# Kernel optimization log

Hardware: AMD Instinct MI355X
Metric: run time of the kernel (lower is better)

The kernel has to match this reference:

```python
import jax
import jax.numpy as jnp
from jax import lax

D_MODEL = 1024
BATCH = 16
SEQ = 256
DEPTH = 2
DEC_BATCH = 2
DEC_SEQ = 2048
PAST_LEN = 256

GRID_W = 64
HEAD_DIM = 64
NA_HEADS = 6
NA_WIN_ROWS = 8
NA_WIN_COLS = 16
ML_HEADS = 4
ML_CHUNK = 64
GQA_HEADS = 6
GQA_KV_HEADS = 2
Q_BLOCK = 128
ROPE_THETA = 10000.0
N_EXPERTS = 16
EC_CAPACITY = 2
EXPERT_HIDDEN = 2816
NORM_EPS = 1e-6
NA_W = NA_HEADS * HEAD_DIM
ML_W = ML_HEADS * HEAD_DIM
GQA_W = GQA_HEADS * HEAD_DIM
GQA_KV_W = GQA_KV_HEADS * HEAD_DIM
MIX_W = NA_W + ML_W + GQA_W
N_GATES = 4 * ML_HEADS
PROJ_SIZES = (NA_W, NA_W, NA_W, ML_W, ML_W, ML_W, ML_W, N_GATES, GQA_W, GQA_KV_W, GQA_KV_W)
PROJ_W = 3 * NA_W + 4 * ML_W + N_GATES + GQA_W + 2 * GQA_KV_W
DEEPNORM_ALPHA = (2 * DEPTH) ** 0.25
DEEPNORM_BETA = (8 * DEPTH) ** -0.25
ATTN_SCALE = HEAD_DIM ** -0.5
F32 = jnp.float32


def layer_norm(x, g, b):
    xf = x.astype(F32)
    mu = jnp.mean(xf, -1, keepdims=True)
    var = jnp.mean(jnp.square(xf - mu), -1, keepdims=True)
    return ((xf - mu) * lax.rsqrt(var + NORM_EPS) * g + b).astype(x.dtype)


def rms_norm(x, g):
    xf = x.astype(F32)
    return (xf * lax.rsqrt(jnp.mean(xf * xf, -1, keepdims=True) + NORM_EPS) * g).astype(x.dtype)


def adaln_modulation(cond, ada_w, ada_b):
    m = jax.nn.silu(cond) @ ada_w + ada_b
    return jnp.split(m, 6, axis=-1)


def modulate(x, shift, scale):
    return x * (1.0 + scale[:, None, :]) + shift[:, None, :]


def heads(a):
    return a.reshape(*a.shape[:-1], a.shape[-1] // HEAD_DIM, HEAD_DIM)


def split_projection(z):
    parts, start = [], 0
    for size in PROJ_SIZES:
        parts.append(z[..., start:start + size])
        start += size
    return parts


def axial_rope(n_tokens):
    t = jnp.arange(n_tokens)
    row = (t // GRID_W).astype(F32)
    col = (t % GRID_W).astype(F32)
    half = HEAD_DIM // 2
    inv = ROPE_THETA ** (-jnp.arange(0, half, 2, dtype=F32) / half)
    ang_r = row[:, None] * inv
    ang_c = col[:, None] * inv
    ang = jnp.concatenate([ang_r, ang_r, ang_c, ang_c], -1)
    return jnp.cos(ang), jnp.sin(ang)


def rotate_half(x):
    x1, x2 = jnp.split(x, 2, -1)
    return jnp.concatenate([-x2, x1], -1)


def apply_axial_rope(x, cos, sin):
    xf = x.astype(F32)
    xr, xc = jnp.split(xf, 2, -1)
    rot = jnp.concatenate([rotate_half(xr), rotate_half(xc)], -1)
    return (xf * cos[:, None, :] + rot * sin[:, None, :]).astype(x.dtype)


def dense_attention(q, k, v):
    B, S, Hq, d = q.shape
    Hk = k.shape[2]
    qg = q.reshape(B, S, Hk, Hq // Hk, d)
    s = jnp.einsum('bqhgd,bkhd->bhgqk', qg, k).astype(F32) * ATTN_SCALE
    p = jax.nn.softmax(s, -1).astype(v.dtype)
    o = jnp.einsum('bhgqk,bkhd->bqhgd', p, v)
    return o.reshape(B, S, Hq * d)


def neighbourhood_attention(q, k, v, rpb, ctx_k, ctx_v):
    B, L, H, d = q.shape
    rows = L // GRID_W
    kr = min(NA_WIN_ROWS, rows)
    kc = NA_WIN_COLS
    r = jnp.arange(rows)
    row_start = jnp.clip(r - kr // 2, 0, rows - kr)
    row_idx = row_start[:, None] + jnp.arange(kr)
    cq = jnp.arange(GRID_W)
    col_start = jnp.clip(cq - kc // 2, 0, GRID_W - kc)
    ck = jnp.arange(GRID_W)
    in_win = (ck[None, :] >= col_start[:, None]) & (ck[None, :] < col_start[:, None] + kc)
    dr = row_idx - r[:, None]
    dc = jnp.clip(ck[None, :] - cq[:, None], -(kc - 1), kc - 1)
    bias = rpb[:, dr[:, None, :, None] + NA_WIN_ROWS - 1, dc[None, :, None, :] + NA_WIN_COLS - 1]
    bias = jnp.transpose(bias, (1, 2, 0, 3, 4)).astype(F32)
    qg = q.reshape(B, rows, GRID_W, H, d)
    kg = k.reshape(B, rows, GRID_W, H, d)[:, row_idx]
    vg = v.reshape(B, rows, GRID_W, H, d)[:, row_idx]
    s_loc = jnp.einsum('brwhd,brjkhd->brwhjk', qg, kg).astype(F32) * ATTN_SCALE + bias[None]
    s_loc = jnp.where(in_win[None, None, :, None, None, :], s_loc, -jnp.inf)
    s_ctx = jnp.einsum('brwhd,bphd->brwhp', qg, ctx_k).astype(F32) * ATTN_SCALE
    n_loc = kr * GRID_W
    s = jnp.concatenate([s_loc.reshape(B, rows, GRID_W, H, n_loc), s_ctx], -1)
    p = jax.nn.softmax(s, -1).astype(v.dtype)
    p_loc = p[..., :n_loc].reshape(B, rows, GRID_W, H, kr, GRID_W)
    p_ctx = p[..., n_loc:]
    o = jnp.einsum('brwhjk,brjkhd->brwhd', p_loc, vg) + jnp.einsum('brwhp,bphd->brwhd', p_ctx, ctx_v)
    return o.reshape(B, L, H * d)


def gqa_latent(q, k, v, ctx_k, ctx_v):
    B, L, Hq, d = q.shape
    Hk = k.shape[2]
    keys = jnp.concatenate([ctx_k, k], 1)
    vals = jnp.concatenate([ctx_v, v], 1)
    qb = q.reshape(B, L // Q_BLOCK, Q_BLOCK, Hk, Hq // Hk, d).transpose(1, 0, 2, 3, 4, 5)

    def block(qi):
        s = jnp.einsum('bqhgd,bkhd->bhgqk', qi, keys).astype(F32) * ATTN_SCALE
        p = jax.nn.softmax(s, -1).astype(vals.dtype)
        return jnp.einsum('bhgqk,bkhd->bqhgd', p, vals)

    o = lax.map(block, qb)
    return o.transpose(1, 0, 2, 3, 4, 5).reshape(B, L, Hq * d)


def mlstm_chunked(q, k, v, log_i, log_f, c0, n0, m0):
    B, H, L, d = q.shape
    T = ML_CHUNK
    nc = L // T

    def to_chunks(a):
        return jnp.moveaxis(a.reshape(B, H, nc, T, *a.shape[3:]), 2, 0)

    xs = tuple(to_chunks(a) for a in (q, k, v, log_i, log_f))
    causal = jnp.tril(jnp.ones((T, T), bool))

    def step(carry, inp):
        c, n, m = carry
        qc, kc, vc, ic, fc = inp
        b = jnp.cumsum(fc, -1)
        dmat = b[..., :, None] - b[..., None, :] + ic[..., None, :]
        dmat = jnp.where(causal, dmat, -jnp.inf)
        m_inter = b + m[..., None]
        m_j = jnp.maximum(m_inter, jnp.max(dmat, -1))
        w = jnp.exp(dmat - m_j[..., None])
        decay = jnp.exp(m_inter - m_j)
        qk = jnp.einsum('bhjd,bhsd->bhjs', qc, kc) * w
        num = decay[..., None] * jnp.einsum('bhjk,bhkv->bhjv', qc, c) + jnp.einsum('bhjs,bhsv->bhjv', qk, vc)
        den = decay * jnp.einsum('bhjk,bhk->bhj', qc, n) + jnp.sum(qk, -1)
        h = num / jnp.maximum(jnp.abs(den), jnp.exp(-m_j))[..., None]
        b_last = b[..., -1]
        g = b_last[..., None] - b + ic
        m_new = jnp.maximum(b_last + m, jnp.max(g, -1))
        ws = jnp.exp(g - m_new[..., None])
        d_last = jnp.exp(b_last + m - m_new)
        c_new = d_last[..., None, None] * c + jnp.einsum('bhs,bhsk,bhsv->bhkv', ws, kc, vc)
        n_new = d_last[..., None] * n + jnp.einsum('bhs,bhsk->bhk', ws, kc)
        return (c_new, n_new, m_new), h

    (c, n, m), h = lax.scan(step, (c0, n0, m0), xs)
    h = jnp.moveaxis(h, 0, 2).reshape(B, H, L, d)
    return h, c, n, m


def mlstm_mix(ml, norm_g, c0, n0, m0):
    q, k, v, o, g = ml
    gi_f, gf_f, gi_b, gf_b = [jnp.swapaxes(a, 1, 2) for a in jnp.split(g.astype(F32), 4, -1)]
    c0, n0, m0 = c0.astype(F32), n0.astype(F32), m0.astype(F32)
    h_f, cf, nf, mf = mlstm_chunked(q, k, v, gi_f, jax.nn.log_sigmoid(gf_f), c0[:, 0], n0[:, 0], m0[:, 0])
    flip = lambda a: jnp.flip(a, 2)
    h_b, cb, nb, mb = mlstm_chunked(flip(q), flip(k), flip(v), flip(gi_b), jax.nn.log_sigmoid(flip(gf_b)),
                                    c0[:, 1], n0[:, 1], m0[:, 1])
    h = h_f + flip(h_b)
    mu = jnp.mean(h, -1, keepdims=True)
    var = jnp.mean(jnp.square(h - mu), -1, keepdims=True)
    h = (h - mu) * lax.rsqrt(var + NORM_EPS)
    B, H, L, d = h.shape
    h = jnp.swapaxes(h, 1, 2).reshape(B, L, H * d) * norm_g
    out = (h * jax.nn.sigmoid(o.astype(F32))).astype(o.dtype)
    return out, (jnp.stack([cf, cb], 1), jnp.stack([nf, nb], 1), jnp.stack([mf, mb], 1))


def mixer_inputs(h, w_in, b_gate, qk_norm_g):
    z = h @ w_in
    na_q, na_k, na_v, ml_q, ml_k, ml_v, ml_o, ml_g, gq_q, gq_k, gq_v = split_projection(z)
    to_bhld = lambda a: jnp.swapaxes(heads(a), 1, 2).astype(F32)
    na = (heads(na_q), heads(na_k), heads(na_v))
    ml = (to_bhld(ml_q), to_bhld(ml_k) * ATTN_SCALE, to_bhld(ml_v), ml_o, ml_g + b_gate)
    gq = (rms_norm(heads(gq_q), qk_norm_g[0]), rms_norm(heads(gq_k), qk_norm_g[1]), heads(gq_v))
    return na, ml, gq


def context_mixers(h, w_in, b_gate, qk_norm_g, ml_norm_g):
    na, ml, gq = mixer_inputs(h, w_in, b_gate, qk_norm_g)
    B = h.shape[0]
    zc = jnp.zeros((B, 2, ML_HEADS, HEAD_DIM, HEAD_DIM), F32)
    zn = jnp.zeros((B, 2, ML_HEADS, HEAD_DIM), F32)
    zm = jnp.zeros((B, 2, ML_HEADS), F32)
    out_a = dense_attention(*na)
    out_b, (sc, sn, sm) = mlstm_mix(ml, ml_norm_g, zc, zn, zm)
    out_c = dense_attention(*gq)
    mixed = jnp.concatenate([out_a, out_b, out_c], -1)
    return mixed, (na[1], na[2], gq[1], gq[2], sc, sn, sm)


def latent_mixers(h, w_in, b_gate, qk_norm_g, ml_norm_g, rpb, ck_a, cv_a, ck_c, cv_c, sc, sn, sm):
    na, ml, gq = mixer_inputs(h, w_in, b_gate, qk_norm_g)
    out_a = neighbourhood_attention(na[0], na[1], na[2], rpb, ck_a, cv_a)
    out_b, _ = mlstm_mix(ml, ml_norm_g, sc, sn, sm)
    cos, sin = axial_rope(h.shape[1])
    out_c = gqa_latent(apply_axial_rope(gq[0], cos, sin), apply_axial_rope(gq[1], cos, sin), gq[2], ck_c, cv_c)
    return jnp.concatenate([out_a, out_b, out_c], -1)


def expert_choice_ffn(x, router_w, w_gate, w_up, w_down):
    n = x.shape[0]
    cap = EC_CAPACITY * n // N_EXPERTS
    aff = jax.nn.softmax((x @ router_w).astype(F32), -1)
    g, idx = lax.top_k(aff.T, cap)
    xe = x[idx]
    hid = jax.nn.silu(jnp.einsum('ecd,edf->ecf', xe, w_gate)) * jnp.einsum('ecd,edf->ecf', xe, w_up)
# ... rest of the reference not shown
```

## Files before the change

### kernel.hip

```cpp
#ifndef EMU
#include <hip/hip_runtime.h>
#define DEV __device__ __forceinline__
#else
#define DEV static inline __attribute__((always_inline))
#endif
#include <stdint.h>
#include <stddef.h>

#ifndef CFG_D
#define CFG_D 1024
#define CFG_BATCH 16
#define CFG_SEQ 256
#define CFG_DEC_BATCH 2
#define CFG_DEC_SEQ 2048
#define CFG_PAST 256
#define CFG_EH 2816
#endif
constexpr int D = CFG_D, BATCH = CFG_BATCH, SEQ = CFG_SEQ, DEC_BATCH = CFG_DEC_BATCH, DEC_SEQ = CFG_DEC_SEQ, PAST = CFG_PAST, EH = CFG_EH;
constexpr int DEPTH = 2, HD = 64, NAH = 6, MLH = 4, GQH = 6, GQKV = 2, NEXP = 16, GRIDW = 64;
constexpr int NP = BATCH * SEQ, NS = DEC_BATCH * DEC_SEQ, NT = NP + NS, NCOND = 1 + DEC_BATCH;
constexpr int PROJ_W = 2832, MIXW = 1024;
constexpr int CAP_P = SEQ / 8, CAP_S = DEC_SEQ / 8, SLOTS = BATCH * CAP_P + DEC_BATCH * CAP_S;
constexpr int ROWS = DEC_SEQ / GRIDW, KR = ROWS < 8 ? ROWS : 8, KC = 16;
constexpr int NCH_P = SEQ / 64, NCH_S = DEC_SEQ / 64;
// ... 413 lines not shown
    }
    __syncthreads();
    for (int kt = 0; kt < nk; kt += 2) {
        const bool t2 = kt + 2 < nk;
        gloadA((kt + 1) * 64, true, 0);
        compute2(0, 0, [&](int g) { if (g & 1) gloadB1((kt + 2) * 64, t2, b0, g >> 1); else lstoreB1(1, b1, g >> 1); });
        lstoreA(1, 0);
        gloadA((kt + 1) * 64, true, 1);
        compute2(0, 2, [&](int g) { if (g & 1) gloadB1((kt + 2) * 64, t2, b0, 4 + (g >> 1)); else lstoreB1(1, b1, 4 + (g >> 1)); });
        lstoreA(1, 1);
        __syncthreads();
        gloadA((kt + 2) * 64, t2, 0);
        compute2(1, 0, [&](int g) { if (g & 1) gloadB1((kt + 3) * 64, t2, b1, g >> 1); else lstoreB1(0, b0, g >> 1); });
        lstoreA(0, 0);
        gloadA((kt + 2) * 64, t2, 1);
        compute2(1, 2, [&](int g) { if (g & 1) gloadB1((kt + 3) * 64, t2, b1, 4 + (g >> 1)); else lstoreB1(0, b0, 4 + (g >> 1)); });
        lstoreA(0, 1);
        __syncthreads();
    }
    }
    if (VAR & 32) { float t = 0.f; for (int i = 0; i < NTW; ++i) t += acc[i][0][0] + acc[i][1][5]; if (t == 123.456f) *(float*)smem = t; }
    else epi(acc);
}

DEV void phase_ada(const Params& p, char* smem) {
    const int tid = get_tid();
    float* siluS = (float*)smem;
    float* red = (float*)(smem + NCOND * D * 4);
    for (int i = tid; i < NCOND * D; i += 512) {
        const int cnd = i / D, k = i % D;
        const float c = cnd == 0 ? p.in[I_CCTX][k] : p.in[I_C][(cnd - 1) * D + k];
        siluS[i] = c * frcp(1.f + fexp(-c));
    }
    __syncthreads();
    constexpr int CPL = 6 * D / 32, NCHUNK = DEPTH * CPL, KG = D / 16;
    float* mods = (float*)(p.ws + WS_MODS);
    const int col = tid & 31, kg = tid >> 5;
    for (int u = blockIdx.x; u < NCHUNK; u += gridDim.x) {
        const int l = u / CPL, c0 = (u % CPL) * 32;
        const float* W = p.in[I_ADAW] + (size_t)l * D * 6 * D + c0 + col;
        float acc[NCOND];
#pragma unroll
        for (int c = 0; c < NCOND; ++c) acc[c] = 0.f;
#pragma unroll 8
        for (int k = kg * KG; k < kg * KG + KG; ++k) {
            const float w = W[(size_t)k * 6 * D];
#pragma unroll
            for (int c = 0; c < NCOND; ++c) acc[c] += siluS[c * D + k] * w;
        }
#pragma unroll
        for (int c = 0; c < NCOND; ++c) red[(kg * NCOND + c) * 32 + col] = acc[c];
        __syncthreads();
        if (tid < 32 * NCOND) {
            const int c = tid >> 5, cc = tid & 31;
            float s = 0.f;
            for (int g = 0; g < 16; ++g) s += red[(g * NCOND + c) * 32 + cc];
            mods[((size_t)l * NCOND + c) * 6 * D + c0 + cc] = s + p.in[I_ADAB][(size_t)l * 6 * D + c0 + cc];
        }
        __syncthreads();
    }
    const int gtid = blockIdx.x * 512 + tid, gsz = gridDim.x * 512;
    float* rope = (float*)(p.ws + WS_ROPE);
    for (int i = gtid; i < 64 * 16; i += gsz) {
        const int pos = i >> 4, fi = i & 15;
        const float inv = fexp2(-(float)(2 * fi) * (13.287712379549449f / 32.f));
        const float ang = (float)pos * inv;
#ifdef EMU
        rope[2 * i] = cosf(ang); rope[2 * i + 1] = sinf(ang);
#else
        rope[2 * i] = __cosf(ang); rope[2 * i + 1] = __sinf(ang);
#endif
    }
    constexpr int NNA = DEC_BATCH * DEPTH * PAST * NAH * HD, NGQ = DEC_BATCH * DEPTH * PAST * GQKV * HD;
    bf16_t* cnak = (bf16_t*)(p.ws + WS_CNAK); bf16_t* cnav = (bf16_t*)(p.ws + WS_CNAV);
    bf16_t* cgqk = (bf16_t*)(p.ws + WS_CGQK); bf16_t* cgqv = (bf16_t*)(p.ws + WS_CGQV);
    for (int i = gtid; i < NNA; i += gsz) { cnak[i] = f2bf(p.in[I_CNAK][i]); cnav[i] = f2bf(p.in[I_CNAV][i]); }
    for (int i = gtid; i < NGQ; i += gsz) { cgqk[i] = f2bf(p.in[I_CGQK][i]); cgqv[i] = f2bf(p.in[I_CGQV][i]); }
}

constexpr int EPL = D / 64;
constexpr int W16ROW = 20;
template <int MODE>
DEV void phase_rows(const Params& p, char* smem, int l) {
    const int tid = get_tid(), lane = tid & 63, wave = tid >> 6;
    float* W16 = (float*)smem;
    const bool need_w = (MODE == 1) || (l < DEPTH);
    if (need_w) {
        for (int i = tid; i < D * 4; i += 512) {
            const int k = i >> 2, q = i & 3;
            const float* src = (MODE == 1) ? p.in[I_RW] + ((size_t)l * D + k) * 16 + q * 4 : p.in[I_WIN] + ((size_t)l * D + k) * PROJ_W + 2176 + q * 4;
            *(f4v*)(W16 + k * W16ROW + q * 4) = *(const f4v*)src;
        }
    }
    __syncthreads();
    const float* mods = (const float*)(p.ws + WS_MODS);
    auto load_row = [&](int t, float (&vr)[EPL], int& ms) {
        const float* rp = (MODE == 1) ? (const float*)(p.ws + WS_U) + (size_t)t * D
                        : (l == 0) ? (t < NP ? p.in[I_XP] + (size_t)t * D : p.in[I_XS] + (size_t)(t - NP) * D) : (const float*)(p.ws + WS_X1) + (size_t)t * D;
#pragma unroll
        for (int j = 0; j < EPL; ++j) vr[j] = rp[lane + 64 * j];
        if (MODE == 0 && l > 0) ms = lane < 16 ? ((const int*)(p.ws + WS_TOKSLOT))[(size_t)t * 16 + lane] : -1;
    };
    const int tstride = gridDim.x * 8;
    float vr[EPL]; int ms = -1;
    {
        const int t0 = blockIdx.x * 8 + wave;
        if (t0 < NT) load_row(t0, vr, ms);
    }
    for (int t = blockIdx.x * 8 + wave; t < NT; t += tstride) {
        const int cnd = tok_cond(t);
        float vn[EPL]; int msn = -1;
#pragma unroll
        for (int j = 0; j < EPL; ++j) vn[j] = 0.f;
        if (t + tstride < NT) load_row(t + tstride, vn, msn);
        float v[EPL];
        if (MODE == 0 && l > 0) {
            const float* g2 = mods + ((size_t)(l - 1) * NCOND + cnd) * 6 * D + 5 * D;
            float f[EPL], gv[EPL];
#pragma unroll
            for (int j = 0; j < EPL; ++j) { f[j] = 0.f; gv[j] = g2[lane + 64 * j]; }
            const int myslot = ms;
            unsigned vm = (unsigned)__ballot(myslot >= 0);
            while (vm) {
                const int e = __builtin_ctz(vm); vm &= vm - 1u;
                const int slot = __shfl(myslot, e);
                const bf16_t* yr = (const bf16_t*)(p.ws + WS_YE) + ((size_t)e * SLOTS + slot) * D;
#pragma unroll
                for (int j = 0; j < EPL; ++j) f[j] += bf2f(yr[lane + 64 * j]);
            }
#pragma unroll
            for (int j = 0; j < EPL; ++j) v[j] = ALPHA * vr[j] + gv[j] * f[j];
        } else {
#pragma unroll
            for (int j = 0; j < EPL; ++j) v[j] = vr[j];
        }
#pragma unroll
        for (int j = 0; j < EPL; ++j) vr[j] = vn[j];
        ms = msn;
        if (!(MODE == 0 && l == 0)) {
            const int li = (MODE == 0) ? (l - 1) * 2 + 1 : l * 2;
            const float* lg = p.in[I_LNG] + (size_t)li * D; const float* lb = p.in[I_LNB] + (size_t)li * D;
            float g[EPL], bb[EPL];
#pragma unroll
            for (int j = 0; j < EPL; ++j) { g[j] = lg[lane + 64 * j]; bb[j] = lb[lane + 64 * j]; }
            float s = 0.f;
#pragma unroll
            for (int j = 0; j < EPL; ++j) s += v[j];
            const float mu = wave_sum(s) * (1.f / D);
            float q = 0.f;
#pragma unroll
            for (int j = 0; j < EPL; ++j) { const float dlt = v[j] - mu; q += dlt * dlt; }
            const float rstd = frsqrt(wave_sum(q) * (1.f / D) + EPS);
            float* dst = (MODE == 1) ? (float*)(p.ws + WS_X1) + (size_t)t * D
                       : (l == DEPTH) ? (t < NP ? p.out + O_YP + (size_t)t * D : p.out + O_YS + (size_t)(t - NP) * D) : (float*)(p.ws + WS_XBUF) + (size_t)t * D;
#pragma unroll
            for (int j = 0; j < EPL; ++j) { v[j] = (v[j] - mu) * rstd * g[j] + bb[j]; dst[lane + 64 * j] = v[j]; }
        }
        if (MODE == 1 || l < DEPTH) {
            const float* sh = mods + ((size_t)l * NCOND + cnd) * 6 * D + (MODE == 1 ? 3 * D : 0); const float* sc = sh + D;
            bf16_t* hb = (bf16_t*)(p.ws + (MODE == 1 ? WS_H2 : WS_HMOD)) + (size_t)t * D;
            {
                float s1[EPL], s0[EPL];
#pragma unroll
                for (int j = 0; j < EPL; ++j) { s1[j] = sc[lane + 64 * j]; s0[j] = sh[lane + 64 * j]; }
#pragma unroll
                for (int j = 0; j < EPL; ++j) { v[j] = v[j] * (1.f + s1[j]) + s0[j]; hb[lane + 64 * j] = f2bf(v[j]); }
            }
            CFENCE();
            float a16[16];
#pragma unroll
            for (int e = 0; e < 16; ++e) a16[e] = 0.f;
#pragma unroll
            for (int j = 0; j < EPL; ++j) {
                const float hv = v[j];
                const float* wr = W16 + (lane + 64 * j) * W16ROW;
#pragma unroll
                for (int q = 0; q < 4; ++q) { const f4v w4 = *(const f4v*)(wr + 4 * q); a16[4 * q] += hv * w4[0]; a16[4 * q + 1] += hv * w4[1]; a16[4 * q + 2] += hv * w4[2]; a16[4 * q + 3] += hv * w4[3]; }
                if (j & 1) CFENCE();
            }
            float mine = -1e30f;
#pragma unroll
            for (int e = 0; e < 16; ++e) { const float sm = wave_sum(a16[e]); if (lane == e) mine = sm; }
            if (MODE == 0) {
                if (lane < 16) ((float*)(p.ws + WS_GATES))[(size_t)t * 16 + lane] = mine + p.in[I_BGATE][l * 16 + lane];
            } else {
                float mx = mine;
                for (int m = 8; m >= 1; m >>= 1) mx = fmaxf(mx, __shfl_xor(mx, m));
                const float ex = lane < 16 ? fexp(mine - mx) : 0.f;
                float sm = ex;
                for (int m = 8; m >= 1; m >>= 1) sm += __shfl_xor(sm, m);
                if (lane < 16) ((float*)(p.ws + WS_AFF))[(size_t)t * 16 + lane] = ex / sm;
            }
        }
    }
}

template <int NPL>
DEV void topk_wave(const Params& p, int tb, int cap, int sbase, int e, int lane) {
    const float* aff = (const float*)(p.ws + WS_AFF);
    int* idx = (int*)(p.ws + WS_IDX); float* gsel = (float*)(p.ws + WS_GSEL); int* tokslot = (int*)(p.ws + WS_TOKSLOT);
    unsigned bits[NPL];
#pragma unroll
    for (int i = 0; i < NPL; ++i) bits[i] = __builtin_bit_cast(unsigned, aff[(size_t)(tb + lane + 64 * i) * 16 + e]);
    unsigned T = 0u;
    for (int b = 30; b >= 0; --b) {
        const unsigned cand = T | (1u << b);
        int cnt = 0;
#pragma unroll
        for (int i = 0; i < NPL; ++i) cnt += __popcll(__ballot(bits[i] >= cand));
        if (cnt >= cap) T = cand;
    }
    int ngt = 0;
#pragma unroll
    for (int i = 0; i < NPL; ++i) ngt += __popcll(__ballot(bits[i] > T));
    int need_eq = cap - ngt, run = 0;
    const unsigned long long lt = (1ull << lane) - 1ull;
#pragma unroll
    for (int i = 0; i < NPL; ++i) {
        const bool eq = bits[i] == T;
        const unsigned long long meq = __ballot(eq);
        const int eqrank = __popcll(meq & lt);
        const bool sel = bits[i] > T || (eq && eqrank < need_eq);
        const unsigned long long ms = __ballot(sel);
        const int t = tb + lane + 64 * i;
        if (sel) { const int slot = sbase + run + __popcll(ms & lt); idx[e * SLOTS + slot] = t; gsel[e * SLOTS + slot] = __builtin_bit_cast(float, bits[i]); tokslot[(size_t)t * 16 + e] = slot; }
        else tokslot[(size_t)t * 16 + e] = -1;
        run += __popcll(ms);
        const int neq = __popcll(meq); need_eq -= neq < need_eq ? neq : need_eq;
    }
}
template <int NPW>
DEV void topk_quad(const Params& p, char* smem, bool valid, int tb, int cap, int sbase, int e, int grp, int wq, int lane) {
    const float* aff = (const float*)(p.ws + WS_AFF);
    int* idx = (int*)(p.ws + WS_IDX); float* gsel = (float*)(p.ws + WS_GSEL); int* tokslot = (int*)(p.ws + WS_TOKSLOT);
    int* cntS = (int*)smem + grp * 64;
    const int t0 = tb + wq * (NPW * 64);
    unsigned bits[NPW];
#pragma unroll
    for (int i = 0; i < NPW; ++i) bits[i] = valid ? __builtin_bit_cast(unsigned, aff[(size_t)(t0 + lane + 64 * i) * 16 + e]) : 0u;
    unsigned T = 0u;
    for (int b = 30; b >= 0; --b) {
        const unsigned cand = T | (1u << b);
        int cnt = 0;
#pragma unroll
        for (int i = 0; i < NPW; ++i) cnt += __popcll(__ballot(bits[i] >= cand));
        if (lane == 0) cntS[(b & 1) * 4 + wq] = cnt;
        __syncthreads();
        const int tot = cntS[(b & 1) * 4] + cntS[(b & 1) * 4 + 1] + cntS[(b & 1) * 4 + 2] + cntS[(b & 1) * 4 + 3];
        if (tot >= cap) T = cand;
    }
    int ngt = 0, neqw = 0;
#pragma unroll
    for (int i = 0; i < NPW; ++i) { ngt += __popcll(__ballot(bits[i] > T)); neqw += __popcll(__ballot(bits[i] == T)); }
    if (lane == 0) { cntS[16 + wq] = ngt; cntS[20 + wq] = neqw; }
    __syncthreads();
    int gt_tot = 0;
    for (int w = 0; w < 4; ++w) gt_tot += cntS[16 + w];
    int rem = cap - gt_tot, run = 0, need_eq = 0;
    for (int w = 0; w < 4; ++w) {
        const int take = cntS[20 + w] < rem ? cntS[20 + w] : rem;
        if (w < wq) run += cntS[16 + w] + take;
        if (w == wq) need_eq = take;
        rem -= take;
    }
    if (!valid) return;
    const unsigned long long lt = (1ull << lane) - 1ull;
#pragma unroll
    for (int i = 0; i < NPW; ++i) {
        const bool eq = bits[i] == T;
        const unsigned long long meq = __ballot(eq);
        const int eqrank = __popcll(meq & lt);
        const bool sel = bits[i] > T || (eq && eqrank < need_eq);
        const unsigned long long ms = __ballot(sel);
        const int t = t0 + lane + 64 * i;
        if (sel) { const int slot = sbase + run + __popcll(ms & lt); idx[e * SLOTS + slot] = t; gsel[e * SLOTS + slot] = __builtin_bit_cast(float, bits[i]); tokslot[(size_t)t * 16 + e] = slot; }
        else tokslot[(size_t)t * 16 + e] = -1;
        run += __popcll(ms);
        const int neq = __popcll(meq); need_eq -= neq < need_eq ? neq : need_eq;
    }
}
DEV void phase_topk(const Params& p, char* smem) {
    const int tid = get_tid(), lane = tid & 63, wave = tid >> 6;
    constexpr int US = DEC_BATCH * NEXP, UP = BATCH * NEXP, NSB = (US + 1) / 2;
    static_assert(DEC_SEQ % 256 == 0, "quarter split");
    for (int ub = blockIdx.x; ub < NSB; ub += gridDim.x) {
        const int u = 2 * ub + (wave >> 2);
        const bool valid = u < US;
        const int b = valid ? u / NEXP : 0, e = valid ? u % NEXP : 0;
        topk_quad<DEC_SEQ / 256>(p, smem, valid, NP + b * DEC_SEQ, CAP_S, BATCH * CAP_P + b * CAP_S, e, wave >> 2, wave & 3, lane);
        __syncthreads();
    }
    const int gw = (gridDim.x - 1 - blockIdx.x) + gridDim.x * wave, nw = gridDim.x * 8;
    for (int u = gw; u < UP; u += nw) { const int b = u / NEXP, e = u % NEXP; topk_wave<SEQ / 64>(p, b * SEQ, CAP_P, b * CAP_P, e, lane); }
}

DEV void store_head_f32(float* dst_f32, const f16v& v0, const f16v& v1, int h) {
#pragma unroll
    for (int ft = 0; ft < 2; ++ft) {
        const f16v& v = ft ? v1 : v0;
#pragma unroll
        for (int g = 0; g < 4; ++g) { f4v o; o[0] = v[4 * g]; o[1] = v[4 * g + 1]; o[2] = v[4 * g + 2]; o[3] = v[4 * g + 3]; *(f4v*)(dst_f32 + ft * 32 + 8 * g + 4 * h) = o; }
    }
}
template <int VAR>
DEV void phase_inproj(const Params& p, char* smem, int l) {
    constexpr int NJ = 22, NU = (NT / 256) * NJ;
    const int tid = get_tid(), lane = tid & 63, wave = tid >> 6, wm = wave & 3, wn = wave >> 2, h = lane >> 5, l31 = lane & 31;
    const bf16_t* hmod = (const bf16_t*)(p.ws + WS_HMOD);
    const float* rope = (const float*)(p.ws + WS_ROPE);
    constexpr int NMB = NT / 256, RPX = (NMB % 8 == 0) ? NMB / 8 : NMB;
    const UnitIter it = unit_iter(NU);
    for (int u = it.i; u < it.end; u += it.step) {
        const int mb = (u / (RPX * NJ)) * RPX + u % RPX, j = (u / RPX) % NJ;
        const int colbase = j < 17 ? 128 * j : 2192 + 128 * (j - 17);
        const unsigned ao = ((unsigned)(mb * 256 + (tid >> 3)) * D + (tid & 7) * 8) * 2;
        const unsigned bvo = (unsigned)(colbase + 4 * (tid & 31)) * 4 + (unsigned)(tid >> 5) * (PROJ_W * 4);
        const unsigned blds = (unsigned)(tid >> 5) * 320u + (unsigned)(tid & 31) * 8u;
        gemm_tile<2, VAR>(smem, make_rsrc(hmod), ao, ao + 128u * D, ao + 256u * D, ao + 384u * D, make_rsrc(p.in[I_WIN] + (size_t)l * D * PROJ_W), bvo, blds, PROJ_W * 4, D, [&](f16v (&acc)[2][2]) {
            int lane_e = lane; VGPR_PIN(lane_e); const int lane = lane_e, l31 = lane_e & 31, h = lane_e >> 5; (void)l31; (void)h;
            const int cb = colbase + wn * 64;
            char* stg = wave_stage_ptr(smem, wave);
            const int t0 = mb * 256 + wm * 64;
            const bool isP = t0 < NP;
            bf16_t* dstb; size_t dstride;
            int f32out = 0, fhead = 0, fheads = 0; size_t fbase = 0;
            int mode = 0;
            if (cb < 1152) {
                const int seg = cb / 384, head = (cb % 384) / 64;
                dstb = (bf16_t*)(p.ws + (seg == 0 ? WS_NAQ : seg == 1 ? WS_NAK : WS_NAV)) + (size_t)t0 * 384 + head * 64; dstride = 384;
                if (seg >= 1 && isP) { f32out = 1; fbase = seg == 1 ? O_NAK : O_NAV; fhead = head; fheads = NAH; }
            } else if (cb < 2176) {
                const int seg = (cb - 1152) / 256, head = ((cb - 1152) % 256) / 64;
                dstb = (bf16_t*)(p.ws + (seg == 0 ? WS_MLQ : seg == 1 ? WS_MLK : seg == 2 ? WS_MLV : WS_MLO)) + (size_t)t0 * 256 + head * 64; dstride = 256;
                mode = seg == 1 ? 1 : 0;
            } else {
                const int c2 = cb - 2192;
                if (c2 < 384) { dstb = (bf16_t*)(p.ws + WS_GQQ) + (size_t)t0 * 384 + (c2 / 64) * 64; dstride = 384; mode = 2; }
                else if (c2 < 512) { const int head = (c2 - 384) / 64; dstb = (bf16_t*)(p.ws + WS_GQK) + (size_t)t0 * 128 + head * 64; dstride = 128; mode = 3;
                                     if (isP) { f32out = 1; fbase = O_GQK; fhead = head; fheads = GQKV; } }
                else { const int head = (c2 - 512) / 64; dstb = (bf16_t*)(p.ws + WS_GQV) + (size_t)t0 * 128 + head * 64; dstride = 128;
                       if (isP) { f32out = 1; fbase = O_GQV; fhead = head; fheads = GQKV; } }
            }
#pragma unroll
            for (int tt = 0; tt < 2; ++tt) {
                const int t = t0 + tt * 32 + l31;
                f16v v0 = acc[0][tt], v1 = acc[1][tt];
                if (mode == 1) { v0 *= ATT_SCALE; v1 *= ATT_SCALE; }
                if (mode >= 2) {
                    float ss = 0.f;
#pragma unroll
                    for (int r = 0; r < 16; ++r) ss += v0[r] * v0[r] + v1[r] * v1[r];
                    ss += __shfl_xor(ss, 32);
                    const float rn = frsqrt(ss * (1.f / 64.f) + EPS);
                    const float* gq = p.in[I_QKG] + ((size_t)l * 2 + (mode == 2 ? 0 : 1)) * 64;
#pragma unroll
                    for (int r = 0; r < 16; ++r) {
                        const int d = (r & 3) + 8 * (r >> 2) + 4 * h;
                        v0[r] *= rn * gq[d]; v1[r] *= rn * gq[32 + d];
                    }
                }
                if (f32out) { const int bP = t / SEQ, sP = t % SEQ; store_head_f32(p.out + fbase + ((((size_t)bP * DEPTH + l) * SEQ + sP) * fheads + fhead) * 64, v0, v1, h); }
                if (mode >= 2 && !isP) {
                    const int pos = (t - NP) % DEC_SEQ, prow = pos / GRIDW, pcol = pos % GRIDW;
#pragma unroll
                    for (int rr = 0; rr < 8; ++rr) {
                        const int fi = (rr & 3) + 8 * ((rr >> 2) & 1) + 4 * h;
                        const float c0 = rope[(prow * 16 + fi) * 2], s0 = rope[(prow * 16 + fi) * 2 + 1];
                        const float c1 = rope[(pcol * 16 + fi) * 2], s1 = rope[(pcol * 16 + fi) * 2 + 1];
                        const float a_lo = v0[rr], a_hi = v0[rr + 8]; v0[rr] = a_lo * c0 - a_hi * s0; v0[rr + 8] = a_hi * c0 + a_lo * s0;
                        const float b_lo = v1[rr], b_hi = v1[rr + 8]; v1[rr] = b_lo * c1 - b_hi * s1; v1[rr + 8] = b_hi * c1 + b_lo * s1;
                    }
                }
                stage64_write_bf16(stg, tt, v0, v1, l31, h);
            }
            stage64_flush_bf16(stg, dstb, dstride, lane);
        });
    }
}

template <int VAR>
DEV void phase_outproj(const Params& p, char* smem, int l) {
    constexpr int NC = D / 128, NU = (NT / 256) * NC;
    const int tid = get_tid(), lane = tid & 63, wave = tid >> 6, wm = wave & 3, wn = wave >> 2, h = lane >> 5, l31 = lane & 31;
    const bf16_t* mixed = (const bf16_t*)(p.ws + WS_MIXED);
    const float* mods = (const float*)(p.ws + WS_MODS);
    float* U = (float*)(p.ws + WS_U);
    constexpr int NMB = NT / 256, RPX = (NMB % 8 == 0) ? NMB / 8 : NMB;
    const UnitIter it = unit_iter(NU);
    for (int u = it.i; u < it.end; u += it.step) {
        const int mb = (u / (RPX * NC)) * RPX + u % RPX, cbk = (u / RPX) % NC;
        const unsigned ao = ((unsigned)(mb * 256 + (tid >> 3)) * MIXW + (tid & 7) * 8) * 2;
        const unsigned bvo = (unsigned)(cbk * 128 + 4 * (tid & 31)) * 4 + (unsigned)(tid >> 5) * (D * 4);
        const unsigned blds = (unsigned)(tid >> 5) * 320u + (unsigned)(tid & 31) * 8u;
        gemm_tile<2, VAR>(smem, make_rsrc(mixed), ao, ao + 128u * MIXW, ao + 256u * MIXW, ao + 384u * MIXW, make_rsrc(p.in[I_WOUT] + (size_t)l * MIXW * D), bvo, blds, D * 4, MIXW, [&](f16v (&acc)[2][2]) {
            int lane_e = lane; VGPR_PIN(lane_e); const int lane = lane_e, l31 = lane_e & 31, h = lane_e >> 5; (void)l31; (void)h;
            char* stg = wave_stage_ptr(smem, wave);
            const int t0 = mb * 256 + wm * 64;
            const float* g1 = mods + ((size_t)l * NCOND + tok_cond(t0)) * 6 * D + 2 * D;
#pragma unroll
            for (int ft = 0; ft < 2; ++ft) {
#pragma unroll
                for (int tt = 0; tt < 2; ++tt)
#pragma unroll
                    for (int g = 0; g < 4; ++g) { f4v o; o[0] = acc[ft][tt][4 * g]; o[1] = acc[ft][tt][4 * g + 1]; o[2] = acc[ft][tt][4 * g + 2]; o[3] = acc[ft][tt][4 * g + 3];
                        *(f4v*)(stg + (tt * 32 + l31) * LROW + (8 * g + 4 * h) * 4) = o; }
                WAVE_SYNC();
                const int f0 = cbk * 128 + wn * 64 + ft * 32 + (lane & 7) * 4;
                const f4v gv = *(const f4v*)(g1 + f0);
#pragma unroll
                for (int i = 0; i < 8; ++i) {
                    const int r = (lane >> 3) + 8 * i, t = t0 + r;
                    const f4v a = *(const f4v*)(stg + r * LROW + (lane & 7) * 16);
                    const float* xr = (l == 0) ? (t < NP ? p.in[I_XP] + (size_t)t * D : p.in[I_XS] + (size_t)(t - NP) * D) : (const float*)(p.ws + WS_XBUF) + (size_t)t * D;
                    const f4v xv = *(const f4v*)(xr + f0);
                    f4v o;
#pragma unroll
                    for (int q = 0; q < 4; ++q) o[q] = ALPHA * xv[q] + gv[q] * a[q];
                    *(f4v*)(U + (size_t)t * D + f0) = o;
                }
                WAVE_SYNC();
            }
        });
    }
}

template <int VAR>
DEV void phase_gateup(const Params& p, char* smem, int l) {
    constexpr int NRB = SLOTS / 256, NCB = EH / 128, NU = NEXP * NCB * NRB;
    const int tid = get_tid(), lane = tid & 63, wave = tid >> 6, wm = wave & 3, wn = wave >> 2, h = lane >> 5, l31 = lane & 31;
    const bf16_t* h2 = (const bf16_t*)(p.ws + WS_H2);
    const int* idx = (const int*)(p.ws + WS_IDX);
    bf16_t* hid = (bf16_t*)(p.ws + WS_HID);
    constexpr int TPC = NU / 8;
#ifdef GU_FORCE_HALF
    constexpr int HT = GU_FORCE_HALF;
#else
    constexpr int HT = (NU % 8 == 0 && TPC % 32 == 16) ? 16 : 0;
#endif
    constexpr int UPC = TPC + HT;
    const bool chunked = (gridDim.x & 7) == 0 && (NU & 7) == 0;
    const UnitIter it = unit_iter(chunked ? 8 * UPC : NU);
    for (int uu = it.i; uu < it.end; uu += it.step) {
        int u = uu, half = -1;
        if (chunked) { const int x = uu / UPC, v = uu % UPC; if (v < TPC - HT) u = x * TPC + v; else { const int hv = v - (TPC - HT); u = x * TPC + (TPC - HT) + (hv >> 1); half = hv & 1; } }
        const int rb = u % NRB, cbk = (u / NRB) % NCB, e = u / (NRB * NCB);
        const int* ip = idx + e * SLOTS + rb * 256 + (tid >> 3);
        const unsigned a0 = ((unsigned)ip[0] * D + (tid & 7) * 8) * 2, a1 = ((unsigned)ip[64] * D + (tid & 7) * 8) * 2;
        const unsigned a2 = ((unsigned)ip[128] * D + (tid & 7) * 8) * 2, a3 = ((unsigned)ip[192] * D + (tid & 7) * 8) * 2;
#ifdef EMU
        const int bw = tid >> 6;
#else
        const int bw = __builtin_amdgcn_readfirstlane(tid >> 6);
#endif
        const int is_up = bw & 1;
        const float* wmat = (is_up ? p.in[I_WU] : p.in[I_WG]) + ((size_t)l * NEXP + e) * D * EH;
        if (half < 0) {
        const int bkr = 2 * (bw >> 1) + ((tid >> 5) & 1), hc = 4 * (tid & 31);
        const int ncol = (hc >> 6) * 128 + (2 * ((hc >> 5) & 1) + is_up) * 32 + (hc & 31);
        const unsigned bvo = (unsigned)(cbk * 128 + hc) * 4 + (unsigned)bkr * (EH * 4);
        const unsigned blds = (unsigned)bkr * 576u + (unsigned)ncol * 2u;
        gemm_tile<4, VAR>(smem, make_rsrc(h2), a0, a1, a2, a3, make_rsrc(wmat), bvo, blds, EH * 4, D, [&](f16v (&acc)[4][2]) {
            int lane_e = lane; VGPR_PIN(lane_e); const int lane = lane_e, l31 = lane_e & 31, h = lane_e >> 5; (void)l31; (void)h;
            char* stg = wave_stage_ptr(smem, wave);
#pragma unroll
            for (int tt = 0; tt < 2; ++tt)
#pragma unroll
                for (int pr = 0; pr < 2; ++pr)
#pragma unroll
                    for (int g = 0; g < 4; ++g) {
                        float o[4];
#pragma unroll
                        for (int q = 0; q < 4; ++q) o[q] = siluf_(acc[2 * pr][tt][4 * g + q]) * acc[2 * pr + 1][tt][4 * g + q];
                        stage64_write4(stg, tt * 32 + l31, pr * 32 + 8 * g + 4 * h, o[0], o[1], o[2], o[3]);
                    }
            stage64_flush_bf16(stg, hid + ((size_t)e * SLOTS + rb * 256 + wm * 64) * EH + cbk * 128 + wn * 64, EH, lane);
        });
        } else {
        const int bkr = 4 * (bw >> 1) + ((tid >> 4) & 3), hc = 4 * (tid & 15);
        const int ncol = (hc >> 5) * 64 + is_up * 32 + (hc & 31);
        const unsigned bvo = (unsigned)(cbk * 128 + half * 64 + hc) * 4 + (unsigned)bkr * (EH * 4);
        const unsigned blds = (unsigned)bkr * 320u + (unsigned)ncol * 2u;
        gemm_tile<2, VAR>(smem, make_rsrc(h2), a0, a1, a2, a3, make_rsrc(wmat), bvo, blds, EH * 4, D, [&](f16v (&acc)[2][2]) {
            int lane_e = lane; VGPR_PIN(lane_e); const int lane = lane_e, l31 = lane_e & 31, h = lane_e >> 5; (void)l31; (void)h;
            char* stg = wave_stage_ptr(smem, wave);
#pragma unroll
            for (int tt = 0; tt < 2; ++tt)
#pragma unroll
                for (int g = 0; g < 4; ++g) {
                    float o[4];
#pragma unroll
                    for (int q = 0; q < 4; ++q) o[q] = siluf_(acc[0][tt][4 * g + q]) * acc[1][tt][4 * g + q];
                    stage64_write4(stg, tt * 32 + l31, 8 * g + 4 * h, o[0], o[1], o[2], o[3]);
                }
            WAVE_SYNC();
            bf16_t* dst0 = hid + ((size_t)e * SLOTS + rb * 256 + wm * 64) * EH + cbk * 128 + half * 64 + wn * 32;
#pragma unroll
            for (int i = 0; i < 4; ++i) { const int r = (lane >> 2) + 16 * i, c = lane & 3; const u4v v = *(const u4v*)(stg + r * LROW + c * 16); *(u4v*)(dst0 + (size_t)r * EH + c * 8) = v; }
            WAVE_SYNC();
        });
        }
    }
}

template <int VAR>
DEV void phase_down(const Params& p, char* smem, int l) {
    constexpr int NRB = SLOTS / 256, NCB = D / 256, NU = NEXP * NCB * NRB;
    const int tid = get_tid(), lane = tid & 63, wave = tid >> 6, wm = wave & 3, wn = wave >> 2, h = lane >> 5, l31 = lane & 31;
    const bf16_t* hid = (const bf16_t*)(p.ws + WS_HID);
    const float* gsel = (const float*)(p.ws + WS_GSEL);
    bf16_t* ye = (bf16_t*)(p.ws + WS_YE);
    const UnitIter it = unit_iter(NU);
    for (int u = it.i; u < it.end; u += it.step) {
        const int rb = u % NRB, cbk = (u / NRB) % NCB, e = u / (NRB * NCB);
        const unsigned ao = ((unsigned)(rb * 256 + (tid >> 3)) * EH + (tid & 7) * 8) * 2;
        const unsigned bvo = (unsigned)(cbk * 256 + 4 * (tid & 63)) * 4 + (unsigned)(tid >> 6) * (D * 4);
        const unsigned blds = (unsigned)(tid >> 6) * 576u + (unsigned)(tid & 63) * 8u;
        gemm_tile<4, VAR>(smem, make_rsrc(hid + (size_t)e * SLOTS * EH), ao, ao + 128u * EH, ao + 256u * EH, ao + 384u * EH, make_rsrc(p.in[I_WD] + ((size_t)l * NEXP + e) * EH * D), bvo, blds, D * 4, EH, [&](f16v (&acc)[4][2]) {
            int lane_e = lane; VGPR_PIN(lane_e); const int lane = lane_e, l31 = lane_e & 31, h = lane_e >> 5; (void)l31; (void)h;
            char* stg = wave_stage_ptr(smem, wave);
            const float gs0 = gsel[e * SLOTS + rb * 256 + wm * 64 + l31], gs1 = gsel[e * SLOTS + rb * 256 + wm * 64 + 32 + l31];
#pragma unroll
            for (int hb = 0; hb < 2; ++hb) {
#pragma unroll
                for (int tt = 0; tt < 2; ++tt) {
                    const float gs = tt ? gs1 : gs0;
#pragma unroll
                    for (int f2 = 0; f2 < 2; ++f2)
#pragma unroll
                        for (int g = 0; g < 4; ++g) { const f16v& a = acc[2 * hb + f2][tt]; stage64_write4(stg, tt * 32 + l31, f2 * 32 + 8 * g + 4 * h, a[4 * g] * gs, a[4 * g + 1] * gs, a[4 * g + 2] * gs, a[4 * g + 3] * gs); }
                }
                stage64_flush_bf16(stg, ye + ((size_t)e * SLOTS + rb * 256 + wm * 64) * D + cbk * 256 + wn * 128 + hb * 64, D, lane);
            }
        });
    }
}

struct AttnDesc {
    const bf16_t* q; int qstride;
    int ntiles, n0;
    const bf16_t *k0, *v0; int stride0;
    const bf16_t *k1, *v1; int stride1;
    int na;
    int r0, rlo;
    const float* rpb;
    bf16_t* out; int ostride;
    float* part;
};
constexpr int ATT_TILE = 64 * LROW;
DEV int na_row_start(int r) { int s = r - KR / 2; s = s < 0 ? 0 : s; return s > ROWS - KR ? ROWS - KR : s; }
DEV void attn_unit(char* smem, const AttnDesc& d) {
    const int tid = get_tid(), lane = tid & 63, wave = tid >> 6, h = lane >> 5, l31 = lane & 31;
    char* Ks = smem; char* Vs = smem + 2 * ATT_TILE; float* rpbS = (float*)(smem + 4 * ATT_TILE);
    if (d.na) { for (int i = tid; i < 15 * 31; i += 512) rpbS[i] = d.rpb[i] * 1.4426950408889634f; }
    const bf16_t* qp = d.q + (size_t)(wave * 32 + l31) * d.qstride + h * 8;
    s8v qf[4];
#pragma unroll
    for (int s = 0; s < 4; ++s) qf[s] = *(const s8v*)(qp + 16 * s);
    float m_run = -1e30f, l_run = 0.f;
    f16v o[2]; o[0] = f16zero(); o[1] = f16zero();
    const int srow = tid >> 3, sch = tid & 7;
    u4v kreg, vreg;
    auto gload = [&](int t) {
        const bf16_t *kp, *vp;
        if (t < d.n0) { const size_t off = (size_t)(t * 64 + srow) * d.stride0 + sch * 8; kp = d.k0 + off; vp = d.v0 + off; }
        else { const size_t off = (size_t)((t - d.n0) * 64 + srow) * d.stride1 + sch * 8; kp = d.k1 + off; vp = d.v1 + off; }
        kreg = *(const u4v*)kp; vreg = *(const u4v*)vp;
    };
    auto lstore = [&](int buf) { *(u4v*)(Ks + buf * ATT_TILE + srow * LROW + sch * 16) = kreg; *(u4v*)(Vs + buf * ATT_TILE + srow * LROW + sch * 16) = vreg; };
    const int qr = d.r0 + (wave >> 1), qw = (wave & 1) * 32 + l31;
    const int rs = na_row_start(qr);
    int cs = qw - KC / 2; cs = cs < 0 ? 0 : (cs > GRIDW - KC ? GRIDW - KC : cs);
    gload(0); lstore(0);
    __syncthreads();
    for (int t = 0; t < d.ntiles; ++t) {
        const int buf = t & 1;
        if (t + 1 < d.ntiles) gload(t + 1);
        const bool local = d.na && t >= d.n0;
        const int kr = d.rlo + (t - d.n0);
        const bool active = !local || (kr >= rs && kr < rs + KR);
        if (active) {
            const char* kb = Ks + buf * ATT_TILE + l31 * LROW + h * 16;
            f16v sa[2];
#pragma unroll
            for (int kt = 0; kt < 2; ++kt) {
                sa[kt] = f16zero();
#pragma unroll
                for (int s = 0; s < 4; ++s) { const s8v kf = *(const s8v*)(kb + kt * 32 * LROW + s * 32); sa[kt] = mfma32(kf, qf[s], sa[kt]); }
            }
            constexpr float C2 = ATT_SCALE * 1.4426950408889634f;
            float mx = -1e30f;
            if (local) {
#pragma unroll
                for (int kt = 0; kt < 2; ++kt)
#pragma unroll
                    for (int r = 0; r < 16; ++r) {
                        const int kc = kt * 32 + (r & 3) + 8 * (r >> 2) + 4 * h;
                        const bool inw = kc >= cs && kc < cs + KC;
                        const int bi = (kr - qr + 7) * 31 + (kc - qw + 15);
                        const float v = inw ? sa[kt][r] * C2 + rpbS[inw ? bi : 0] : -1e30f;
                        sa[kt][r] = v; mx = fmaxf(mx, v);
                    }
            } else {
#pragma unroll
                for (int kt = 0; kt < 2; ++kt)
#pragma unroll
                    for (int r = 0; r < 16; ++r) mx = fmaxf(mx, sa[kt][r]);
                mx *= C2;
            }
            mx = fmaxf(mx, __shfl_xor(mx, 32));
            if (__ballot(mx > m_run) != 0ull) {
                const float m_new = fmaxf(m_run, mx);
                const float alpha = fexp2(m_run - m_new);
                l_run *= alpha; m_run = m_new;
                o[0] *= alpha; o[1] *= alpha;
            }
            float ps = 0.f;
            if (local) {
#pragma unroll
                for (int kt = 0; kt < 2; ++kt)
#pragma unroll
                    for (int r = 0; r < 16; ++r) { const float pv = fexp2(sa[kt][r] - m_run); sa[kt][r] = pv; ps += pv; }
            } else {
#pragma unroll
                for (int kt = 0; kt < 2; ++kt)
#pragma unroll
                    for (int r = 0; r < 16; ++r) { const float pv = fexp2(sa[kt][r] * C2 - m_run); sa[kt][r] = pv; ps += pv; }
            }
            l_run += ps;
            const char* vb = Vs + buf * ATT_TILE + (4 * h + ((lane & 15) >> 2)) * LROW + (((lane >> 4) & 1) * 16 + 4 * (lane & 3)) * 2;
#pragma unroll
            for (int ks = 0; ks < 4; ++ks) {
                const int kt = ks >> 1, rb = 8 * (ks & 1);
                u4v pk; pk[0] = pack2(sa[kt][rb], sa[kt][rb + 1]); pk[1] = pack2(sa[kt][rb + 2], sa[kt][rb + 3]);
                pk[2] = pack2(sa[kt][rb + 4], sa[kt][rb + 5]); pk[3] = pack2(sa[kt][rb + 6], sa[kt][rb + 7]);
                const s8v pf = __builtin_bit_cast(s8v, pk);
                const char* vk = vb + (kt * 32 + 16 * (ks & 1)) * LROW;
#pragma unroll
                for (int dt = 0; dt < 2; ++dt) {
                    const s4v lo = lds_tr16(vk + dt * 64), hi = lds_tr16(vk + 8 * LROW + dt * 64);
                    s8v vf; vf[0] = lo[0]; vf[1] = lo[1]; vf[2] = lo[2]; vf[3] = lo[3]; vf[4] = hi[0]; vf[5] = hi[1]; vf[6] = hi[2]; vf[7] = hi[3];
                    o[dt] = mfma32(vf, pf, o[dt]);
                }
            }
        }
        if (t + 1 < d.ntiles) lstore(buf ^ 1);
        __syncthreads();
    }
    const float l_tot = l_run + __shfl_xor(l_run, 32);
    const int qrow = wave * 32 + l31;
    if (d.part) {
        float* po = d.part + (size_t)qrow * 64;
#pragma unroll
        for (int dt = 0; dt < 2; ++dt)
#pragma unroll
            for (int g = 0; g < 4; ++g) { f4v v; v[0] = o[dt][4 * g]; v[1] = o[dt][4 * g + 1]; v[2] = o[dt][4 * g + 2]; v[3] = o[dt][4 * g + 3]; *(f4v*)(po + dt * 32 + 8 * g + 4 * h) = v; }
        if (h == 0) { d.part[256 * 64 + qrow] = m_run; d.part[256 * 64 + 256 + qrow] = l_tot; }
    } else {
        const float inv = 1.f / l_tot;
        bf16_t* po = d.out + (size_t)qrow * d.ostride;
#pragma unroll
        for (int dt = 0; dt < 2; ++dt)
#pragma unroll
            for (int g = 0; g < 4; ++g) {
                u2v pk; pk[0] = pack2(o[dt][4 * g] * inv, o[dt][4 * g + 1] * inv); pk[1] = pack2(o[dt][4 * g + 2] * inv, o[dt][4 * g + 3] * inv);
                *(u2v*)(po + dt * 32 + 8 * g + 4 * h) = pk;
            }
    }
}

DEV int ml_sidx(int grp, int b, int head, int c) { return grp == 0 ? ((b * MLH + head) * NCH_P + c) : BATCH * MLH * NCH_P + ((b * MLH + head) * NCH_S + c); }
DEV float lane_prefix_sum(float v, int lane) { for (int dlt = 1; dlt < 64; dlt <<= 1) { const float o = __shfl(v, lane - dlt); if (lane >= dlt) v += o; } return v; }
DEV float lane_prefix_max(float v, int lane) { for (int dlt = 1; dlt < 64; dlt <<= 1) { const float o = __shfl(v, lane - dlt); if (lane >= dlt) v = fmaxf(v, o); } return v; }

DEV void mlstm_summary_unit(const Params& p, char* smem, int grp, int b, int head, int c) {
    const int tid = get_tid(), lane = tid & 63, wave = tid >> 6, h = lane >> 5, l31 = lane & 31;
    char* KT = smem;
    char* VT = smem + 2 * ATT_TILE;
    float* wsS = (float*)(smem + 3 * ATT_TILE);
    float* scal = wsS + 128;
// ... 466 lines not shown
```

Before: 1.330 ms.

## Use wider 256-column input-projection tiles with 128-column tail split for balance

The input projection GEMM now mostly uses 256x256 output tiles (gemm_tile<4>) instead of 256x128. This cuts the number of times the A operand is re-streamed and raises arithmetic intensity per tile. A configurable number of wide tiles per chunk is kept, and the rest are split back into two 128-column halves so the work still divides evenly across the persistent blocks. The per-head epilogue moves into a shared helper. In exchange, wider tiles need more registers and LDS, which may lower occupancy.

```diff
diff --git a/kernel.hip b/kernel.hip
--- a/kernel.hip
+++ b/kernel.hip
@@ -739,79 +739,106 @@
         for (int g = 0; g < 4; ++g) { f4v o; o[0] = v[4 * g]; o[1] = v[4 * g + 1]; o[2] = v[4 * g + 2]; o[3] = v[4 * g + 3]; *(f4v*)(dst_f32 + ft * 32 + 8 * g + 4 * h) = o; }
     }
 }
+DEV void inproj_head(const Params& p, char* stg, const float* rope, int l, int t0, int cb, const f16v& a00, const f16v& a10, const f16v& a01, const f16v& a11, int lane) {
+    const int l31 = lane & 31, h = lane >> 5;
+    const bool isP = t0 < NP;
+    bf16_t* dstb; size_t dstride;
+    int f32out = 0, fhead = 0, fheads = 0; size_t fbase = 0;
+    int mode = 0;
+    if (cb < 1152) {
+        const int seg = cb / 384, head = (cb % 384) / 64;
+        dstb = (bf16_t*)(p.ws + (seg == 0 ? WS_NAQ : seg == 1 ? WS_NAK : WS_NAV)) + (size_t)t0 * 384 + head * 64; dstride = 384;
+        if (seg >= 1 && isP) { f32out = 1; fbase = seg == 1 ? O_NAK : O_NAV; fhead = head; fheads = NAH; }
+    } else if (cb < 2176) {
+        const int seg = (cb - 1152) / 256, head = ((cb - 1152) % 256) / 64;
+        dstb = (bf16_t*)(p.ws + (seg == 0 ? WS_MLQ : seg == 1 ? WS_MLK : seg == 2 ? WS_MLV : WS_MLO)) + (size_t)t0 * 256 + head * 64; dstride = 256;
+        mode = seg == 1 ? 1 : 0;
+    } else {
+        const int c2 = cb - 2192;
+        if (c2 < 384) { dstb = (bf16_t*)(p.ws + WS_GQQ) + (size_t)t0 * 384 + (c2 / 64) * 64; dstride = 384; mode = 2; }
+        else if (c2 < 512) { const int head = (c2 - 384) / 64; dstb = (bf16_t*)(p.ws + WS_GQK) + (size_t)t0 * 128 + head * 64; dstride = 128; mode = 3;
+                             if (isP) { f32out = 1; fbase = O_GQK; fhead = head; fheads = GQKV; } }
+        else { const int head = (c2 - 512) / 64; dstb = (bf16_t*)(p.ws + WS_GQV) + (size_t)t0 * 128 + head * 64; dstride = 128;
+               if (isP) { f32out = 1; fbase = O_GQV; fhead = head; fheads = GQKV; } }
+    }
+#pragma unroll
+    for (int tt = 0; tt < 2; ++tt) {
+        const int t = t0 + tt * 32 + l31;
+        f16v v0 = tt ? a01 : a00, v1 = tt ? a11 : a10;
+        if (mode == 1) { v0 *= ATT_SCALE; v1 *= ATT_SCALE; }
+        if (mode >= 2) {
+            float ss = 0.f;
+#pragma unroll
+            for (int r = 0; r < 16; ++r) ss += v0[r] * v0[r] + v1[r] * v1[r];
+            ss += __shfl_xor(ss, 32);
+            const float rn = frsqrt(ss * (1.f / 64.f) + EPS);
+            const float* gq = p.in[I_QKG] + ((size_t)l * 2 + (mode == 2 ? 0 : 1)) * 64;
+#pragma unroll
+            for (int r = 0; r < 16; ++r) {
+                const int d = (r & 3) + 8 * (r >> 2) + 4 * h;
+                v0[r] *= rn * gq[d]; v1[r] *= rn * gq[32 + d];
+            }
+        }
+        if (f32out) { const int bP = t / SEQ, sP = t % SEQ; store_head_f32(p.out + fbase + ((((size_t)bP * DEPTH + l) * SEQ + sP) * fheads + fhead) * 64, v0, v1, h); }
+        if (mode >= 2 && !isP) {
+            const int pos = (t - NP) % DEC_SEQ, prow = pos / GRIDW, pcol = pos % GRIDW;
+#pragma unroll
+            for (int rr = 0; rr < 8; ++rr) {
+                const int fi = (rr & 3) + 8 * ((rr >> 2) & 1) + 4 * h;
+                const float c0 = rope[(prow * 16 + fi) * 2], s0 = rope[(prow * 16 + fi) * 2 + 1];
+                const float c1 = rope[(pcol * 16 + fi) * 2], s1 = rope[(pcol * 16 + fi) * 2 + 1];
+                const float a_lo = v0[rr], a_hi = v0[rr + 8]; v0[rr] = a_lo * c0 - a_hi * s0; v0[rr + 8] = a_hi * c0 + a_lo * s0;
+                const float b_lo = v1[rr], b_hi = v1[rr + 8]; v1[rr] = b_lo * c1 - b_hi * s1; v1[rr + 8] = b_hi * c1 + b_lo * s1;
+            }
+        }
+        stage64_write_bf16(stg, tt, v0, v1, l31, h);
+    }
+    stage64_flush_bf16(stg, dstb, dstride, lane);
+}
 template <int VAR>
 DEV void phase_inproj(const Params& p, char* smem, int l) {
-    constexpr int NJ = 22, NU = (NT / 256) * NJ;
-    const int tid = get_tid(), lane = tid & 63, wave = tid >> 6, wm = wave & 3, wn = wave >> 2, h = lane >> 5, l31 = lane & 31;
+    constexpr int NJ4 = 11, NMB = NT / 256, RPX = (NMB % 8 == 0) ? NMB / 8 : NMB, TPC = RPX * NJ4;
+#ifdef IP_FORCE_FULL
+    constexpr int FT = IP_FORCE_FULL;
+#else
+    constexpr int FT = (NMB % 8 == 0 && TPC > 32) ? 32 : 0;
+#endif
+    constexpr int UPC = FT + 2 * (TPC - FT), NCHUNK = (NMB % 8 == 0) ? 8 : 1;
+    const int tid = get_tid(), lane = tid & 63, wave = tid >> 6, wm = wave & 3, wn = wave >> 2;
     const bf16_t* hmod = (const bf16_t*)(p.ws + WS_HMOD);
     const float* rope = (const float*)(p.ws + WS_ROPE);
-    constexpr int NMB = NT / 256, RPX = (NMB % 8 == 0) ? NMB / 8 : NMB;
-    const UnitIter it = unit_iter(NU);
-    for (int u = it.i; u < it.end; u += it.step) {
-        const int mb = (u / (RPX * NJ)) * RPX + u % RPX, j = (u / RPX) % NJ;
-        const int colbase = j < 17 ? 128 * j : 2192 + 128 * (j - 17);
+    const bool chunked = (gridDim.x & 7) == 0 && NCHUNK == 8;
+    const UnitIter it = unit_iter(NCHUNK * UPC);
+    for (int uu = it.i; uu < it.end; uu += it.step) {
+        const int x = uu / UPC, v = uu % UPC;
+        const int tl = v < FT ? v : FT + ((v - FT) >> 1), half = v < FT ? -1 : ((v - FT) & 1);
+        const int mb = x * RPX + tl % RPX, j4 = tl / RPX;
+        (void)chunked;
         const unsigned ao = ((unsigned)(mb * 256 + (tid >> 3)) * D + (tid & 7) * 8) * 2;
-        const unsigned bvo = (unsigned)(colbase + 4 * (tid & 31)) * 4 + (unsigned)(tid >> 5) * (PROJ_W * 4);
-        const unsigned blds = (unsigned)(tid >> 5) * 320u + (unsigned)(tid & 31) * 8u;
-        gemm_tile<2, VAR>(smem, make_rsrc(hmod), ao, ao + 128u * D, ao + 256u * D, ao + 384u * D, make_rsrc(p.in[I_WIN] + (size_t)l * D * PROJ_W), bvo, blds, PROJ_W * 4, D, [&](f16v (&acc)[2][2]) {
-            int lane_e = lane; VGPR_PIN(lane_e); const int lane = lane_e, l31 = lane_e & 31, h = lane_e >> 5; (void)l31; (void)h;
-            const int cb = colbase + wn * 64;
-            char* stg = wave_stage_ptr(smem, wave);
-            const int t0 = mb * 256 + wm * 64;
-            const bool isP = t0 < NP;
-            bf16_t* dstb; size_t dstride;
-            int f32out = 0, fhead = 0, fheads = 0; size_t fbase = 0;
-            int mode = 0;
-            if (cb < 1152) {
-                const int seg = cb / 384, head = (cb % 384) / 64;
-                dstb = (bf16_t*)(p.ws + (seg == 0 ? WS_NAQ : seg == 1 ? WS_NAK : WS_NAV)) + (size_t)t0 * 384 + head * 64; dstride = 384;
-                if (seg >= 1 && isP) { f32out = 1; fbase = seg == 1 ? O_NAK : O_NAV; fhead = head; fheads = NAH; }
-            } else if (cb < 2176) {
-                const int seg = (cb - 1152) / 256, head = ((cb - 1152) % 256) / 64;
-                dstb = (bf16_t*)(p.ws + (seg == 0 ? WS_MLQ : seg == 1 ? WS_MLK : seg == 2 ? WS_MLV : WS_MLO)) + (size_t)t0 * 256 + head * 64; dstride = 256;
-                mode = seg == 1 ? 1 : 0;
-            } else {
-                const int c2 = cb - 2192;
-                if (c2 < 384) { dstb = (bf16_t*)(p.ws + WS_GQQ) + (size_t)t0 * 384 + (c2 / 64) * 64; dstride = 384; mode = 2; }
-                else if (c2 < 512) { const int head = (c2 - 384) / 64; dstb = (bf16_t*)(p.ws + WS_GQK) + (size_t)t0 * 128 + head * 64; dstride = 128; mode = 3;
-                                     if (isP) { f32out = 1; fbase = O_GQK; fhead = head; fheads = GQKV; } }
-                else { const int head = (c2 - 512) / 64; dstb = (bf16_t*)(p.ws + WS_GQV) + (size_t)t0 * 128 + head * 64; dstride = 128;
-                       if (isP) { f32out = 1; fbase = O_GQV; fhead = head; fheads = GQKV; } }
-            }
-#pragma unroll
-            for (int tt = 0; tt < 2; ++tt) {
-                const int t = t0 + tt * 32 + l31;
-                f16v v0 = acc[0][tt], v1 = acc[1][tt];
-                if (mode == 1) { v0 *= ATT_SCALE; v1 *= ATT_SCALE; }
-                if (mode >= 2) {
-                    float ss = 0.f;
-#pragma unroll
-                    for (int r = 0; r < 16; ++r) ss += v0[r] * v0[r] + v1[r] * v1[r];
-                    ss += __shfl_xor(ss, 32);
-                    const float rn = frsqrt(ss * (1.f / 64.f) + EPS);
-                    const float* gq = p.in[I_QKG] + ((size_t)l * 2 + (mode == 2 ? 0 : 1)) * 64;
-#pragma unroll
-                    for (int r = 0; r < 16; ++r) {
-                        const int d = (r & 3) + 8 * (r >> 2) + 4 * h;
-                        v0[r] *= rn * gq[d]; v1[r] *= rn * gq[32 + d];
-                    }
+        if (half < 0) {
+            const int colbase = 256 * j4;
+            const int zc = colbase + 4 * (tid & 63);
+            const unsigned bvo = (unsigned)(zc < 2176 ? zc : zc + 16) * 4 + (unsigned)(tid >> 6) * (PROJ_W * 4);
+            const unsigned blds = (unsigned)(tid >> 6) * 576u + (unsigned)(tid & 63) * 8u;
+            gemm_tile<4, VAR>(smem, make_rsrc(hmod), ao, ao + 128u * D, ao + 256u * D, ao + 384u * D, make_rsrc(p.in[I_WIN] + (size_t)l * D * PROJ_W), bvo, blds, PROJ_W * 4, D, [&](f16v (&acc)[4][2]) {
+                int lane_e = lane; VGPR_PIN(lane_e);
+                char* stg = wave_stage_ptr(smem, wave);
+#pragma unroll
+                for (int hh = 0; hh < 2; ++hh) {
+                    const int fh = colbase + wn * 128 + hh * 64;
+                    inproj_head(p, stg, rope, l, mb * 256 + wm * 64, fh < 2176 ? fh : fh + 16, acc[2 * hh][0], acc[2 * hh + 1][0], acc[2 * hh][1], acc[2 * hh + 1][1], lane_e);
                 }
-                if (f32out) { const int bP = t / SEQ, sP = t % SEQ; store_head_f32(p.out + fbase + ((((size_t)bP * DEPTH + l) * SEQ + sP) * fheads + fhead) * 64, v0, v1, h); }
-                if (mode >= 2 && !isP) {
-                    const int pos = (t - NP) % DEC_SEQ, prow = pos / GRIDW, pcol = pos % GRIDW;
-#pragma unroll
-                    for (int rr = 0; rr < 8; ++rr) {
-                        const int fi = (rr & 3) + 8 * ((rr >> 2) & 1) + 4 * h;
-                        const float c0 = rope[(prow * 16 + fi) * 2], s0 = rope[(prow * 16 + fi) * 2 + 1];
-                        const float c1 = rope[(pcol * 16 + fi) * 2], s1 = rope[(pcol * 16 + fi) * 2 + 1];
-                        const float a_lo = v0[rr], a_hi = v0[rr + 8]; v0[rr] = a_lo * c0 - a_hi * s0; v0[rr + 8] = a_hi * c0 + a_lo * s0;
-                        const float b_lo = v1[rr], b_hi = v1[rr + 8]; v1[rr] = b_lo * c1 - b_hi * s1; v1[rr + 8] = b_hi * c1 + b_lo * s1;
-                    }
-                }
-                stage64_write_bf16(stg, tt, v0, v1, l31, h);
-            }
-            stage64_flush_bf16(stg, dstb, dstride, lane);
-        });
+            });
+        } else {
+            const int j = 2 * j4 + half;
+            const int colbase = j < 17 ? 128 * j : 2192 + 128 * (j - 17);
+            const unsigned bvo = (unsigned)(colbase + 4 * (tid & 31)) * 4 + (unsigned)(tid >> 5) * (PROJ_W * 4);
+            const unsigned blds = (unsigned)(tid >> 5) * 320u + (unsigned)(tid & 31) * 8u;
+            gemm_tile<2, VAR>(smem, make_rsrc(hmod), ao, ao + 128u * D, ao + 256u * D, ao + 384u * D, make_rsrc(p.in[I_WIN] + (size_t)l * D * PROJ_W), bvo, blds, PROJ_W * 4, D, [&](f16v (&acc)[2][2]) {
+                int lane_e = lane; VGPR_PIN(lane_e);
+                inproj_head(p, wave_stage_ptr(smem, wave), rope, l, mb * 256 + wm * 64, colbase + wn * 64, acc[0][0], acc[1][0], acc[0][1], acc[1][1], lane_e);
+            });
+        }
     }
 }
 
```

After: 1.316 ms. Within noise of the previous version (-1.0%).
